# Optimization experiments

Hardware: AMD Instinct MI355X
Metric: run time of the kernel (lower is better)

Reference implementation:

```python
import math
import jax
import jax.numpy as jnp
from jax import lax
import numpy as np

D_MODEL = 1024
BATCH = 4
SEQ = 8192
DEPTH = 2

N_BRANCH = 4
BRANCH_WIDTH = 256
MLA_HEADS = 4
MLA_Q_LORA = 384
MLA_KV_LORA = 128
MLA_NOPE = 64
MLA_ROPE = 32
MLA_V = 64
FNET_GROUPS = 4
FNET_GROUP_DIM = 64
DIFF_HEADS = 4
DIFF_HEAD_DIM = 32
HGRN_HEADS = 4
HGRN_KEY_DIM = 64
HGRN_VAL_DIM = 64
HGRN_CHUNK = 64
D_FF = -(-8 * D_MODEL // (3 * 256)) * 256

ROPE_THETA = 10000.0
Q_BLOCK = 128
EPS = 1e-6

IN_WIDTHS = (
    MLA_Q_LORA,
    MLA_KV_LORA,
    MLA_ROPE,
    FNET_GROUPS * FNET_GROUP_DIM,
    2 * DIFF_HEADS * DIFF_HEAD_DIM,
    2 * DIFF_HEADS * DIFF_HEAD_DIM,
    DIFF_HEADS * 2 * DIFF_HEAD_DIM,
    HGRN_HEADS * HGRN_KEY_DIM,
    HGRN_HEADS * HGRN_VAL_DIM,
    HGRN_HEADS * HGRN_KEY_DIM,
    HGRN_HEADS * HGRN_KEY_DIM,
    HGRN_HEADS * HGRN_VAL_DIM,
    N_BRANCH * D_MODEL,
)
IN_TOTAL = sum(IN_WIDTHS)


def rmsnorm(x, g):
    xf = x.astype(jnp.float32)
    y = xf * lax.rsqrt(jnp.mean(xf * xf, axis=-1, keepdims=True) + EPS)
    return (y * g.astype(jnp.float32)).astype(x.dtype)


def split_cols(z, widths):
    offsets = [int(o) for o in np.cumsum(widths)[:-1]]
    return jnp.split(z, offsets, axis=-1)


def rope_tables(seq_len, dim):
    inv_freq = 1.0 / (ROPE_THETA ** (jnp.arange(0, dim, 2, dtype=jnp.float32) / dim))
    ang = jnp.arange(seq_len, dtype=jnp.float32)[:, None] * inv_freq[None, :]
    return jnp.cos(ang), jnp.sin(ang)


def apply_rope(t, cos, sin):
    tf = t.astype(jnp.float32)
    t1, t2 = jnp.split(tf, 2, axis=-1)
    c = cos[None, :, None, :]
    s = sin[None, :, None, :]
    return jnp.concatenate([t1 * c - t2 * s, t1 * s + t2 * c], axis=-1).astype(t.dtype)


def to_query_blocks(t):
    b, s, h, d = t.shape
    return t.reshape(b, s // Q_BLOCK, Q_BLOCK, h, d).transpose(1, 0, 2, 3, 4)


def from_query_blocks(t):
    nb, b, qb, h, d = t.shape
    return t.transpose(1, 0, 2, 3, 4).reshape(b, nb * qb, h, d)


def block_softmax_attention(q, k, v, scale):
    def one_block(qb):
        s = jnp.einsum('bqhd,bkhd->bhqk', qb, k).astype(jnp.float32) * scale
        p = jax.nn.softmax(s, axis=-1)
        return jnp.einsum('bhqk,bkhd->bqhd', p.astype(v.dtype), v)
    return from_query_blocks(lax.map(one_block, to_query_blocks(q)))


def block_diff_attention(q1, q2, k1, k2, v, lam, scale):
    def one_block(qs):
        qb1, qb2 = qs
        s1 = jnp.einsum('bqhd,bkhd->bhqk', qb1, k1).astype(jnp.float32) * scale
        s2 = jnp.einsum('bqhd,bkhd->bhqk', qb2, k2).astype(jnp.float32) * scale
        p = jax.nn.softmax(s1, axis=-1) - lam * jax.nn.softmax(s2, axis=-1)
        return jnp.einsum('bhqk,bkhd->bqhd', p.astype(v.dtype), v)
    return from_query_blocks(lax.map(one_block, (to_query_blocks(q1), to_query_blocks(q2))))


def mla_mixer(c_q, c_kv, k_rope, g_qa, w_uq, g_kva, w_ukv, g_qn, g_kn, cos, sin):
    b, s, _ = c_q.shape
    qk_dim = MLA_NOPE + MLA_ROPE
    q = (rmsnorm(c_q, g_qa) @ w_uq).reshape(b, s, MLA_HEADS, qk_dim)
    kv = (rmsnorm(c_kv, g_kva) @ w_ukv).reshape(b, s, MLA_HEADS, MLA_NOPE + MLA_V)
    k_nope, v = jnp.split(kv, [MLA_NOPE], axis=-1)
    k_pe = jnp.broadcast_to(k_rope[:, :, None, :], (b, s, MLA_HEADS, MLA_ROPE))
    k = jnp.concatenate([k_nope, k_pe], axis=-1)
    q = rmsnorm(q, g_qn)
    k = rmsnorm(k, g_kn)
    q = jnp.concatenate([q[..., :MLA_NOPE], apply_rope(q[..., MLA_NOPE:], cos, sin)], axis=-1)
    k = jnp.concatenate([k[..., :MLA_NOPE], apply_rope(k[..., MLA_NOPE:], cos, sin)], axis=-1)
    o = block_softmax_attention(q, k, v, qk_dim ** -0.5)
    return o.reshape(b, s, MLA_HEADS * MLA_V)


def fnet_mixer(u):
    b, s, _ = u.shape
    uf = u.astype(jnp.float32).reshape(b, s, FNET_GROUPS, FNET_GROUP_DIM)
    y = jnp.fft.fft2(uf, axes=(1, 3), norm='ortho').real
    return y.reshape(b, s, FNET_GROUPS * FNET_GROUP_DIM).astype(u.dtype)


def diff_mixer(q_in, k_in, v_in, g_qn, g_kn, lq1, lk1, lq2, lk2, g_sub, layer_idx, cos, sin):
    b, s, _ = q_in.shape
    d = DIFF_HEAD_DIM
    q = apply_rope(rmsnorm(q_in.reshape(b, s, 2 * DIFF_HEADS, d), g_qn), cos, sin)
    k = apply_rope(rmsnorm(k_in.reshape(b, s, 2 * DIFF_HEADS, d), g_kn), cos, sin)
    q = q.reshape(b, s, DIFF_HEADS, 2, d)
    k = k.reshape(b, s, DIFF_HEADS, 2, d)
    v = v_in.reshape(b, s, DIFF_HEADS, 2 * d)
    lambda_init = 0.8 - 0.6 * math.exp(-0.3 * layer_idx)
    lam = (jnp.exp(jnp.sum(lq1.astype(jnp.float32) * lk1.astype(jnp.float32)))
           - jnp.exp(jnp.sum(lq2.astype(jnp.float32) * lk2.astype(jnp.float32)))
           + lambda_init)
    o = block_diff_attention(q[:, :, :, 0], q[:, :, :, 1], k[:, :, :, 0], k[:, :, :, 1], v, lam, d ** -0.5)
    o = rmsnorm(o, g_sub) * (1.0 - lambda_init)
    return o.reshape(b, s, DIFF_HEADS * 2 * d)


def hgrn2_chunk_scan(q, k, v, log_f):
    b, s, h, dk = q.shape
    dv = v.shape[-1]
    c = HGRN_CHUNK
    n_chunks = s // c

    def chunks(t):
        return t.reshape(b, n_chunks, c, h, t.shape[-1]).transpose(1, 0, 3, 2, 4)

    lower_tri = jnp.tril(jnp.ones((c, c), dtype=bool))[:, :, None]

    def step(state, inp):
        qc, kc, vc, lc = inp
        cum = jnp.cumsum(lc, axis=2)
        inter = jnp.einsum('bhtk,bhkv->bhtv', qc * jnp.exp(cum), state)
        rel = cum[:, :, :, None, :] - cum[:, :, None, :, :]
        decay = jnp.exp(jnp.where(lower_tri, rel, -jnp.inf))
        scores = jnp.einsum('bhtk,bhtsk,bhsk->bhts', qc, decay, kc)
        intra = jnp.einsum('bhts,bhsv->bhtv', scores, vc)
        last = cum[:, :, -1:, :]
        new_state = (jnp.exp(last[:, :, 0, :])[..., None] * state
                     + jnp.einsum('bhsk,bhsv->bhkv', kc * jnp.exp(last - cum), vc))
        return new_state, inter + intra

    init = jnp.zeros((b, h, dk, dv), jnp.float32)
    _, o = lax.scan(step, init, (chunks(q), chunks(k), chunks(v), chunks(log_f)))
    return o.transpose(1, 0, 3, 2, 4).reshape(b, s, h, dv)


def hgrn2_mixer(q_in, i_in, f_fwd_in, f_bwd_in, g_in, lb_fwd, lb_bwd, g_on):
    b, s, _ = q_in.shape
    h, dk, dv = HGRN_HEADS, HGRN_KEY_DIM, HGRN_VAL_DIM
    q = q_in.astype(jnp.float32).reshape(b, s, h, dk)
    v = i_in.astype(jnp.float32).reshape(b, s, h, dv)

    def forget(z, lb):
        lbh = lb.reshape(h, dk)
        f = lbh + (1.0 - lbh) * jax.nn.sigmoid(z.astype(jnp.float32).reshape(b, s, h, dk))
        return 1.0 - f, jnp.log(f)

    k_f, lf_f = forget(f_fwd_in, lb_fwd)
    k_b, lf_b = forget(f_bwd_in, lb_bwd)
    o_fwd = hgrn2_chunk_scan(q, k_f, v, lf_f)
    o_bwd = jnp.flip(hgrn2_chunk_scan(jnp.flip(q, 1), jnp.flip(k_b, 1), jnp.flip(v, 1), jnp.flip(lf_b, 1)), 1)
    o = rmsnorm(o_fwd + o_bwd, g_on) * jax.nn.sigmoid(g_in.astype(jnp.float32).reshape(b, s, h, dv))
    return o.reshape(b, s, h * dv).astype(q_in.dtype)


def setup_inputs(seed: int = 0) -> dict:
    key = jax.random.key(seed)
    ks = jax.random.split(key, 24)
    L = DEPTH
    qk_m = MLA_NOPE + MLA_ROPE

    def nrm(k, shape, scale):
        return jax.random.normal(k, shape, jnp.float32) * scale

    def gain(k, shape):
        return 1.0 + 0.02 * jax.random.normal(k, shape, jnp.float32)

    return {
        'x': nrm(ks[0], (BATCH, SEQ, D_MODEL), 1.0),
        'ln_mix': gain(ks[1], (L, D_MODEL)),
        'w_in': nrm(ks[2], (L, D_MODEL, IN_TOTAL), D_MODEL ** -0.5),
        'mla_g_qa': gain(ks[3], (L, MLA_Q_LORA)),
        'mla_w_uq': nrm(ks[4], (L, MLA_Q_LORA, MLA_HEADS * qk_m), MLA_Q_LORA ** -0.5),
        'mla_g_kva': gain(ks[5], (L, MLA_KV_LORA)),
        'mla_w_ukv': nrm(ks[6], (L, MLA_KV_LORA, MLA_HEADS * (MLA_NOPE + MLA_V)), MLA_KV_LORA ** -0.5),
        'mla_g_qn': gain(ks[7], (L, qk_m)),
        'mla_g_kn': gain(ks[8], (L, qk_m)),
        'diff_g_qn': gain(ks[9], (L, DIFF_HEAD_DIM)),
        'diff_g_kn': gain(ks[10], (L, DIFF_HEAD_DIM)),
        'diff_lq1': nrm(ks[11], (L, DIFF_HEAD_DIM), 0.1),
        'diff_lk1': nrm(ks[12], (L, DIFF_HEAD_DIM), 0.1),
        'diff_lq2': nrm(ks[13], (L, DIFF_HEAD_DIM), 0.1),
        'diff_lk2': nrm(ks[14], (L, DIFF_HEAD_DIM), 0.1),
        'diff_g_sub': gain(ks[15], (L, 2 * DIFF_HEAD_DIM)),
        'hgrn_lb_logits': nrm(ks[16], (2, L, HGRN_HEADS * HGRN_KEY_DIM), 0.5),
        'hgrn_g_on': gain(ks[17], (L, HGRN_VAL_DIM)),
        'w_branch': nrm(ks[18], (L, N_BRANCH, BRANCH_WIDTH, D_MODEL), BRANCH_WIDTH ** -0.5),
        'w_out': nrm(ks[19], (L, D_MODEL, D_MODEL), D_MODEL ** -0.5),
        'ln_ffn': gain(ks[20], (L, D_MODEL)),
        'w_gate_up': nrm(ks[21], (L, D_MODEL, 2 * D_FF), D_MODEL ** -0.5),
        'w_down': nrm(ks[22], (L, D_FF, D_MODEL), D_FF ** -0.5),
    }


def reference(x, ln_mix, w_in, mla_g_qa, mla_w_uq, mla_g_kva, mla_w_ukv, mla_g_qn, mla_g_kn,
              diff_g_qn, diff_g_kn, diff_lq1, diff_lk1, diff_lq2, diff_lk2, diff_g_sub,
              hgrn_lb_logits, hgrn_g_on, w_branch, w_out, ln_ffn, w_gate_up, w_down):
    seq_len = x.shape[1]
    cos_m, sin_m = rope_tables(seq_len, MLA_ROPE)
    cos_d, sin_d = rope_tables(seq_len, DIFF_HEAD_DIM)
    lb_p = jax.nn.softmax(hgrn_lb_logits.astype(jnp.float32), axis=1)
    lower_bounds = jnp.cumsum(lb_p, axis=1) - lb_p[:, :1]

    for l in range(DEPTH):
        h = rmsnorm(x, ln_mix[l])
        z = h @ w_in[l]
        (c_q, c_kv, k_rope, fnet_in, dq, dk, dv,
         hq, hi, hf_fwd, hf_bwd, hg, gate_logits) = split_cols(z, IN_WIDTHS)

        o_mla = mla_mixer(c_q, c_kv, k_rope, mla_g_qa[l], mla_w_uq[l], mla_g_kva[l], mla_w_ukv[l],
                          mla_g_qn[l], mla_g_kn[l], cos_m, sin_m)
        o_fnet = fnet_mixer(fnet_in)
        o_diff = diff_mixer(dq, dk, dv, diff_g_qn[l], diff_g_kn[l], diff_lq1[l], diff_lk1[l],
                            diff_lq2[l], diff_lk2[l], diff_g_sub[l], l, cos_d, sin_d)
        o_hgrn = hgrn2_mixer(hq, hi, hf_fwd, hf_bwd, hg, lower_bounds[0, l], lower_bounds[1, l],
                             hgrn_g_on[l])

        merged = jnp.zeros_like(x)
        for n, o_branch in enumerate((o_mla, o_fnet, o_diff, o_hgrn)):
            gate = jax.nn.sigmoid(gate_logits[..., n * D_MODEL:(n + 1) * D_MODEL].astype(jnp.float32))
            merged = merged + gate.astype(x.dtype) * (o_branch @ w_branch[l, n])
        x = x + merged @ w_out[l]

        h2 = rmsnorm(x, ln_ffn[l])
        g_part, u_part = jnp.split(h2 @ w_gate_up[l], 2, axis=-1)
        x = x + (jax.nn.silu(g_part) * u_part) @ w_down[l]
    return x
```

## Files before the change

kernel.hip:

```cpp
#include <hip/hip_runtime.h>
#include <hip/hip_cooperative_groups.h>
#include <cstdio>
namespace cg = cooperative_groups;

#ifndef MK_ONE_LAUNCH
#define MK_ONE_LAUNCH 1
#endif

#define DI __device__ __forceinline__
typedef unsigned short u16;
typedef __bf16 bf2_t __attribute__((ext_vector_type(2)));
typedef float f2_t __attribute__((ext_vector_type(2)));
using bf16x8 = __attribute__((ext_vector_type(8))) short;
using s16x4 = __attribute__((ext_vector_type(4))) short;
using f32x16 = __attribute__((ext_vector_type(16))) float;
using u32x4 = __attribute__((ext_vector_type(4))) unsigned;
#define MFMA(a, b, c) __builtin_amdgcn_mfma_f32_32x32x16_bf16((a), (b), (c), 0, 0, 0)

constexpr int T = 32768, SEQ = 8192, ZW = 2336, INW = 6944, DFF = 2816;
constexpr float EPS = 1e-6f;
constexpr float LOG2E = 1.4426950408889634f;

constexpr size_t O_WZ = 0;
constexpr size_t O_WF = O_WZ + 2432ull * 1024 * 2;
// ... 410 lines not shown
  }
  *(uint4*)(KT + k * 72 + w * 16) = pack8(kv);
  *(uint4*)(KT + k * 72 + w * 16 + 8) = pack8(kv + 8);
  *(uint4*)(VT + k * 72 + w * 16) = pack8(vv);
  *(uint4*)(VT + k * 72 + w * 16 + 8) = pack8(vv + 8);
  if (w == 0) DEC[(size_t)item * 64 + k] = expf(total);
  __syncthreads();
  const int mt = w >> 1, nt = w & 1;
  f32x16 acc;
#pragma unroll
  for (int r = 0; r < 16; ++r) acc[r] = 0.f;
#pragma unroll
  for (int ks = 0; ks < 4; ++ks) {
    const bf16x8 a = *(const bf16x8*)(VT + (mt * 32 + l31) * 72 + ks * 16 + hh * 8);
    const bf16x8 bq = *(const bf16x8*)(KT + (nt * 32 + l31) * 72 + ks * 16 + hh * 8);
    acc = MFMA(a, bq, acc);
  }
#pragma unroll
  for (int r = 0; r < 16; ++r) ST[(size_t)item * 4096 + (mt * 32 + crow(r, hh)) * 64 + nt * 32 + l31] = f2bf(acc[r]);
  __syncthreads();
}

DI void hgrn_h2(const Params& p) {
  char* ws = p.ws;
  u16* ST = (u16*)(ws + O_ST);
  const float* DEC = (const float*)(ws + O_DEC);
  for (int pi = bidx() * 256 + tidx(); pi < 32 * 2048; pi += gridDim.x * 256) {
    const int chain = pi >> 11, e2 = pi & 2047, dir = chain & 1;
    const int k = (2 * e2) & 63;
    float s0 = 0.f, s1 = 0.f;
#pragma unroll 8
    for (int c = 0; c < 128; ++c) {
      const int chunk = dir ? 127 - c : c;
      const size_t item = (size_t)chain * 128 + chunk;
      unsigned* ptr = (unsigned*)(ST + item * 4096 + 2 * e2);
      const unsigned u = *ptr;
      const float2 d = *(const float2*)(DEC + item * 64 + k);
      *ptr = pack2(s0, s1);
      s0 = d.x * s0 + bflo(u);
      s1 = d.y * s1 + bfhi(u);
    }
  }
}

DI void hgrn_h3(const Params& p, int l, int item, u16* sm) {
  char* ws = p.ws;
  const u16* Z = (const u16*)(ws + O_Z);
  const u16* ST = (const u16*)(ws + O_ST);
  u16* OH = (u16*)(ws + O_OH);
  const int chunk = item & 127, h = (item >> 7) & 3, b = item >> 9;
  const int tid = tidx(), k = tid & 63, w = tid >> 6, lane = tid & 63, l31 = lane & 31, hh = lane >> 5;
  const size_t tok0 = (size_t)b * 8192 + chunk * 64;
  u16* Q1 = sm;
  u16* Q2 = sm + 64 * 72;
  u16* KT = sm + 2 * 64 * 72;
  u16* VT = sm + 3 * 64 * 72;
  float* tot = (float*)(sm + 4 * 64 * 72);
  float* ssum = tot + 256;
  const int vt = w >> 1, tt = w & 1;
  {
    float vv[16];
#pragma unroll
    for (int j = 0; j < 16; ++j) vv[j] = bf2f(Z[(tok0 + w * 16 + j) * ZW + 1312 + h * 64 + k]);
    *(uint4*)(VT + k * 72 + w * 16) = pack8(vv);
    *(uint4*)(VT + k * 72 + w * 16 + 8) = pack8(vv + 8);
  }
  f32x16 O;
#pragma unroll
  for (int r = 0; r < 16; ++r) O[r] = 0.f;
  for (int dir = 0; dir < 2; ++dir) {
    float cum[16], kk[16], total;
    hgrn_gates(Z + tok0 * ZW + (dir ? 1824 : 1568) + h * 64 + k, hgrn_lb(p, l, dir, h * 64 + k), dir, w, k, tot, cum, kk, total);
    const float ref = 0.5f * total;
#pragma unroll
    for (int j = 0; j < 16; ++j) {
      const int t = w * 16 + j;
      const float q = bf2f(Z[(tok0 + t) * ZW + 1056 + h * 64 + k]);
      Q1[t * 72 + k] = f2bf(q * expf(cum[j] - ref));
      Q2[t * 72 + k] = f2bf(q * expf(cum[j]));
      KT[t * 72 + k] = f2bf(kk[j] * expf(ref - cum[j]));
    }
    __syncthreads();
    const size_t sti = ((size_t)((b * 4 + h) * 2 + dir) * 128 + chunk) * 4096;
#pragma unroll
    for (int sb = 0; sb < 2; ++sb) {
      f32x16 sc;
#pragma unroll
      for (int r = 0; r < 16; ++r) sc[r] = 0.f;
#pragma unroll
      for (int ks = 0; ks < 4; ++ks) {
        const bf16x8 a = *(const bf16x8*)(KT + (sb * 32 + l31) * 72 + ks * 16 + hh * 8);
        const bf16x8 bq = *(const bf16x8*)(Q1 + (tt * 32 + l31) * 72 + ks * 16 + hh * 8);
        sc = MFMA(a, bq, sc);
      }
      const int tcol = tt * 32 + l31;
      float pm[16];
#pragma unroll
      for (int r = 0; r < 16; ++r) {
        const int srow = sb * 32 + crow(r, hh);
        const bool keep = dir ? (srow >= tcol) : (srow <= tcol);
        pm[r] = keep ? sc[r] : 0.f;
      }
#pragma unroll
      for (int ts = 0; ts < 2; ++ts) {
        const uint4 pk = pack8(pm + 8 * ts);
        const bf16x8 pf = __builtin_bit_cast(bf16x8, pk);
        const u16* vp = VT + (vt * 32 + l31) * 72 + sb * 32 + ts * 16 + hh * 4;
        const s16x4 lo = *(const s16x4*)vp;
        const s16x4 hi = *(const s16x4*)(vp + 8);
        const bf16x8 vf = __builtin_shufflevector(lo, hi, 0, 1, 2, 3, 4, 5, 6, 7);
        O = MFMA(vf, pf, O);
      }
    }
#pragma unroll
    for (int ks = 0; ks < 4; ++ks) {
      const bf16x8 a = *(const bf16x8*)(ST + sti + (vt * 32 + l31) * 64 + ks * 16 + hh * 8);
      const bf16x8 bq = *(const bf16x8*)(Q2 + (tt * 32 + l31) * 72 + ks * 16 + hh * 8);
      O = MFMA(a, bq, O);
    }
    __syncthreads();
  }
  float ss = 0.f;
#pragma unroll
  for (int r = 0; r < 16; ++r) ss += O[r] * O[r];
  ss += __shfl_xor(ss, 32);
  if (hh == 0) ssum[vt * 64 + tt * 32 + l31] = ss;
  __syncthreads();
  const float rr = rsqrtf((ssum[tt * 32 + l31] + ssum[64 + tt * 32 + l31]) * (1.f / 64.f) + EPS);
  const size_t tok = tok0 + tt * 32 + l31;
  const float* gon = p.in[17] + l * 64;
#pragma unroll
  for (int i = 0; i < 4; ++i) {
    const int v0 = vt * 32 + 8 * i + 4 * hh;
    const uint2 hg = *(const uint2*)(Z + tok * ZW + 2080 + h * 64 + v0);
    const float g0 = 1.f / (1.f + expf(-bflo(hg.x))), g1 = 1.f / (1.f + expf(-bfhi(hg.x)));
    const float g2 = 1.f / (1.f + expf(-bflo(hg.y))), g3 = 1.f / (1.f + expf(-bfhi(hg.y)));
    uint2 o;
    o.x = pack2(O[4 * i + 0] * rr * gon[v0 + 0] * g0, O[4 * i + 1] * rr * gon[v0 + 1] * g1);
    o.y = pack2(O[4 * i + 2] * rr * gon[v0 + 2] * g2, O[4 * i + 3] * rr * gon[v0 + 3] * g3);
    *(uint2*)(OH + tok * 256 + h * 64 + v0) = o;
  }
  __syncthreads();
}

DI void prep_diff(const Params& p, int l, int blk) {
  char* ws = p.ws;
  const u16* Z = (const u16*)(ws + O_Z);
  const float* rc = (const float*)(ws + O_RC);
  const float* rs = (const float*)(ws + O_RS);
  for (int g = 0; g < 4; ++g) {
    const int isk = g >> 1;
    const int idx = tidx() + 256 * (g & 1);
    const int tl = idx >> 3, j = idx & 7;
    const int tok = blk * 64 + tl, b = tok >> 13, s = tok & 8191;
    const u16* src = Z + (size_t)tok * ZW + (isk ? 800 : 544) + j * 32;
    const float* gain = p.in[isk ? 10 : 9] + l * 32;
    float x[32];
#pragma unroll
    for (int i = 0; i < 4; ++i) unpack8(*(const uint4*)(src + 8 * i), x + 8 * i);
    float ss = 0.f;
#pragma unroll
    for (int i = 0; i < 32; ++i) ss += x[i] * x[i];
    const float r = rsqrtf(ss * (1.f / 32.f) + EPS);
#pragma unroll
    for (int i = 0; i < 32; ++i) x[i] = x[i] * r * gain[i];
    const float sc = isk ? 1.f : 0.17677669529663687f * LOG2E;
#pragma unroll
    for (int i = 0; i < 16; ++i) {
      const float c = rc[s * 16 + i], sn = rs[s * 16 + i];
      const float a = x[i], bb = x[i + 16];
      x[i] = (a * c - bb * sn) * sc;
      x[i + 16] = (a * sn + bb * c) * sc;
    }
    const int hd = j >> 1, mp = j & 1;
    u16* dst = (u16*)(ws + (isk ? O_KD : O_QD)) + ((((size_t)b * 4 + hd) * 2 + mp) * 8192 + s) * 32;
#pragma unroll
    for (int i = 0; i < 4; ++i) *(uint4*)(dst + 8 * i) = pack8(x + 8 * i);
  }
}

DI void prep_mla(const Params& p, int l, int blk) {
  char* ws = p.ws;
  const u16* Z = (const u16*)(ws + O_Z);
  const float* rc = (const float*)(ws + O_RC);
  const float* rs = (const float*)(ws + O_RS);
  const int tl = tidx() >> 2, hd = tidx() & 3;
  const int tok = blk * 64 + tl, b = tok >> 13, s = tok & 8191;
  for (int isk = 0; isk < 2; ++isk) {
    float x[96];
    if (!isk) {
      const u16* src = (const u16*)(ws + O_QRAW) + (size_t)tok * 384 + hd * 96;
#pragma unroll
      for (int i = 0; i < 12; ++i) unpack8(*(const uint4*)(src + 8 * i), x + 8 * i);
    } else {
      const u16* src = (const u16*)(ws + O_KN) + (size_t)tok * 256 + hd * 64;
#pragma unroll
      for (int i = 0; i < 8; ++i) unpack8(*(const uint4*)(src + 8 * i), x + 8 * i);
      const u16* src2 = Z + (size_t)tok * ZW + 512;
#pragma unroll
      for (int i = 0; i < 4; ++i) unpack8(*(const uint4*)(src2 + 8 * i), x + 64 + 8 * i);
    }
    const float* gain = p.in[isk ? 8 : 7] + l * 96;
    float ss = 0.f;
#pragma unroll
    for (int i = 0; i < 96; ++i) ss += x[i] * x[i];
    const float r = rsqrtf(ss * (1.f / 96.f) + EPS);
#pragma unroll
    for (int i = 0; i < 96; ++i) x[i] = x[i] * r * gain[i];
    const float sc = isk ? 1.f : 0.10206207261596575f * LOG2E;
#pragma unroll
    for (int i = 0; i < 64; ++i) x[i] *= sc;
#pragma unroll
    for (int i = 0; i < 16; ++i) {
      const float c = rc[s * 16 + i], sn = rs[s * 16 + i];
      const float a = x[64 + i], bb = x[80 + i];
      x[64 + i] = (a * c - bb * sn) * sc;
      x[80 + i] = (a * sn + bb * c) * sc;
    }
    u16* dst = (u16*)(ws + (isk ? O_KM : O_QM)) + (((size_t)b * 4 + hd) * 8192 + s) * 96;
#pragma unroll
    for (int i = 0; i < 12; ++i) *(uint4*)(dst + 8 * i) = pack8(x + 8 * i);
  }
}

#define SEG_LOOP(it, base, n) \
  _Pragma("unroll 1") for (int it = (int)((bidx() + gridDim.x - ((base) % gridDim.x)) % gridDim.x); it < (n); it += gridDim.x)

DI void ph_c(const Params& p, int l, u16* sm) {
  char* ws = p.ws;
  const u16* Z = (const u16*)(ws + O_Z);
  float* rstd = (float*)((char*)sm + 73728);
  SEG_LOOP(it, 0, 768) {
    const int tn = it % 3, tm = it / 3;
    f32x16 acc[2][2]; zero_acc<2>(acc);
    const u16* A = Z + (size_t)tm * 128 * ZW;
    block_rstd(A, ZW, 384, rstd);
    gemm_ml<2, 1>(A, ZW, (const u16*)(ws + O_WUQ) + (size_t)tn * 128 * 384, 384, 384, acc, sm);
    u16* dst = (u16*)(ws + O_QRAW);
    epi<2>(acc, [&](int m, int n, float v) { dst[(size_t)(tm * 128 + m) * 384 + tn * 128 + n] = f2bf(v * rstd[m]); });
    __syncthreads();
  }
  SEG_LOOP(it, 768, 512) {
    const int tn = it & 1, tm = it >> 1;
    f32x16 acc[2][2]; zero_acc<2>(acc);
    const u16* A = Z + (size_t)tm * 128 * ZW + 384;
    block_rstd(A, ZW, 128, rstd);
    gemm_ml<2, 1>(A, ZW, (const u16*)(ws + O_WKN) + (size_t)tn * 128 * 128, 128, 128, acc, sm);
    u16* dst = (u16*)(ws + O_KN);
    epi<2>(acc, [&](int m, int n, float v) { dst[(size_t)(tm * 128 + m) * 256 + tn * 128 + n] = f2bf(v * rstd[m]); });
    __syncthreads();
  }
  SEG_LOOP(it, 1280, 512) {
    const int tmf = it & 1, nt = it >> 1;
    f32x16 acc[2][2]; zero_acc<2>(acc);
    const u16* B = Z + (size_t)nt * 128 * ZW + 384;
    block_rstd(B, ZW, 128, rstd);
    gemm_ml<2, 1>((const u16*)(ws + O_WV) + (size_t)tmf * 128 * 128, 128, B, ZW, 128, acc, sm);
    u16* dst = (u16*)(ws + O_VMT);
    epi<2>(acc, [&](int m, int n, float v) { dst[(size_t)(tmf * 128 + m) * T + nt * 128 + n] = f2bf(v * rstd[n]); });
    __syncthreads();
  }
  SEG_LOOP(it, 1792, 1024) {
    const int tmE = it & 1, tn = it >> 1;
    f32x16 acc[2][2]; zero_acc<2>(acc);
    gemm_ml<2, 1>((const u16*)(ws + O_E1) + (size_t)tmE * 128 * 128, 128, (const u16*)(ws + O_UT) + (size_t)tn * 128 * 128, 128, 128, acc, sm);
    u16* GT = (u16*)(ws + O_GT);
    const int lane = tidx() & 63, wave = tidx() >> 6, l31 = lane & 31, hh = lane >> 5, wm = wave >> 1, wn = wave & 1;
#pragma unroll
    for (int nt = 0; nt < 2; ++nt)
#pragma unroll
      for (int r = 0; r < 16; ++r) {
        const float re = acc[0][nt][r], im = acc[1][nt][r];
        const int p1 = tmE * 64 + wm * 32 + crow(r, hh);
        const int n = tn * 128 + wn * 64 + nt * 32 + l31;
        const int b = n >> 14, c = (n >> 6) & 255, s2 = n & 63;
        const float fr = (float)(s2 * p1) * (1.f / 8192.f);
        const float cs = __builtin_amdgcn_cosf(fr), sn = __builtin_amdgcn_sinf(fr);
        const float re2 = re * cs + im * sn, im2 = im * cs - re * sn;
        *(unsigned*)(GT + ((((size_t)(b * 128 + p1)) * 256 + c) * 64 + s2) * 2) = pack2(re2, im2);
      }
  }
  SEG_LOOP(it, 2816, 512) { prep_diff(p, l, it); }
  SEG_LOOP(it, 3328, 4096) { hgrn_h1(p, l, it, sm); }
}

DI void ph_d(const Params& p, int l, u16* sm) {
  char* ws = p.ws;
  SEG_LOOP(tn, 0, 1024) {
    f32x16 acc[2][2]; zero_acc<2>(acc);
    gemm_ml<2, 1>((const u16*)(ws + O_E2), 128, (const u16*)(ws + O_GT) + (size_t)tn * 128 * 128, 128, 128, acc, sm);
    u16* OF = (u16*)(ws + O_OF);
    epi<2>(acc, [&](int m, int n, float v) {
      const int sel = m >> 6, p2 = m & 63;
      const int nn = tn * 128 + n;
      const int b = nn >> 15, p1 = (nn >> 8) & 127, c = nn & 255;
      const size_t tok = (size_t)b * 8192 + p1 + 128 * p2;
      OF[tok * 512 + sel * 256 + c] = f2bf(v);
    });
  }
  SEG_LOOP(it, 1024, 512) { prep_mla(p, l, it); }
  hgrn_h2(p);
}

template <int DK, int NMAP>
DI void attn_core(const u16* __restrict__ Qb, const u16* __restrict__ Kb, long mapstride, const u16* __restrict__ VTb, int q0,
                  f32x16 (&O)[NMAP][2], float (&ls)[NMAP], u16* sm) {
  constexpr int KS = DK / 16, KROW = DK + 8, KT_E = NMAP * 64 * KROW, VROW = 68, BUF = KT_E + 64 * VROW;
  constexpr int KCH = 64 * DK / 8 / 256;
  constexpr int CPR = DK / 8;
  const int tid = tidx(), lane = tid & 63, wave = tid >> 6, l31 = lane & 31, hh = lane >> 5;
  bf16x8 qf[NMAP][KS];
  {
    const int query = q0 + wave * 32 + l31;
#pragma unroll
    for (int mp = 0; mp < NMAP; ++mp)
#pragma unroll
      for (int ks = 0; ks < KS; ++ks) qf[mp][ks] = *(const bf16x8*)(Qb + mp * mapstride + (long)query * DK + ks * 16 + hh * 8);
  }
  uint4 rk[NMAP][KCH], rv[2];
#pragma unroll
  for (int mp = 0; mp < NMAP; ++mp) {
    ls[mp] = 0.f;
#pragma unroll
    for (int dt = 0; dt < 2; ++dt)
#pragma unroll
      for (int r = 0; r < 16; ++r) O[mp][dt][r] = 0.f;
  }
  auto gl = [&](int kt) {
#pragma unroll
    for (int mp = 0; mp < NMAP; ++mp)
#pragma unroll
      for (int i = 0; i < KCH; ++i) rk[mp][i] = *(const uint4*)(Kb + mp * mapstride + (long)kt * 64 * DK + (tid + 256 * i) * 8);
#pragma unroll
    for (int i = 0; i < 2; ++i) {
      const int c = tid + 256 * i, d = c >> 3, cc = c & 7;
      rv[i] = *(const uint4*)(VTb + (long)d * T + kt * 64 + cc * 8);
    }
  };
  auto sw = [&](int buf) {
    u16* ks_ = sm + buf * BUF;
    u16* vs_ = ks_ + KT_E;
#pragma unroll
    for (int mp = 0; mp < NMAP; ++mp)
#pragma unroll
      for (int i = 0; i < KCH; ++i) {
        const int c = tid + 256 * i, row = c / CPR, col = c % CPR;
        *(uint4*)(ks_ + (mp * 64 + row) * KROW + col * 8) = rk[mp][i];
      }
#pragma unroll
    for (int i = 0; i < 2; ++i) {
      const int c = tid + 256 * i, d = c >> 3, cc = c & 7;
      uint2* dst = (uint2*)(vs_ + d * VROW + cc * 8);
      dst[0] = make_uint2(rv[i].x, rv[i].y);
      dst[1] = make_uint2(rv[i].z, rv[i].w);
    }
  };
  gl(0);
  sw(0);
  __syncthreads();
  constexpr int NKT = SEQ / 64;
  for (int kt = 0; kt < NKT; ++kt) {
    const int buf = kt & 1;
    if (kt + 1 < NKT) gl(kt + 1);
    const u16* ks_ = sm + buf * BUF;
    const u16* vs_ = ks_ + KT_E;
#pragma unroll
    for (int sb = 0; sb < 2; ++sb) {
      bf16x8 pf[NMAP][2];
#pragma unroll
      for (int mp = 0; mp < NMAP; ++mp) {
        f32x16 s;
#pragma unroll
        for (int r = 0; r < 16; ++r) s[r] = 0.f;
#pragma unroll
        for (int ks = 0; ks < KS; ++ks) {
          const bf16x8 kf = *(const bf16x8*)(ks_ + (mp * 64 + sb * 32 + l31) * KROW + ks * 16 + hh * 8);
          s = MFMA(kf, qf[mp][ks], s);
        }
        float pr[16];
        float a = 0.f;
#pragma unroll
        for (int r = 0; r < 16; ++r) { pr[r] = __builtin_amdgcn_exp2f(s[r]); a += pr[r]; }
        ls[mp] += a;
        pf[mp][0] = __builtin_bit_cast(bf16x8, pack8(pr));
        pf[mp][1] = __builtin_bit_cast(bf16x8, pack8(pr + 8));
      }
#pragma unroll
      for (int ts = 0; ts < 2; ++ts)
#pragma unroll
        for (int dt = 0; dt < 2; ++dt) {
          const u16* vp = vs_ + (dt * 32 + l31) * VROW + sb * 32 + ts * 16 + hh * 4;
          const s16x4 lo = *(const s16x4*)vp;
          const s16x4 hi = *(const s16x4*)(vp + 8);
          const bf16x8 vf = __builtin_shufflevector(lo, hi, 0, 1, 2, 3, 4, 5, 6, 7);
#pragma unroll
          for (int mp = 0; mp < NMAP; ++mp) O[mp][dt] = MFMA(vf, pf[mp][ts], O[mp][dt]);
        }
    }
    if (kt + 1 < NKT) sw(buf ^ 1);
    __syncthreads();
  }
#pragma unroll
  for (int mp = 0; mp < NMAP; ++mp) ls[mp] += __shfl_xor(ls[mp], 32);
}

DI void attn_mla(const Params& p, int l, int id, u16* sm) {
  char* ws = p.ws;
  const int lane = tidx() & 63, wave = tidx() >> 6, l31 = lane & 31, hh = lane >> 5;
  const int bh = id >> 6, qb = id & 63, b = bh >> 2, hd = bh & 3;
  const int q0 = qb * 128;
  const size_t tok = (size_t)b * 8192 + q0 + wave * 32 + l31;
  f32x16 O[1][2];
  float ls[1];
  attn_core<96, 1>((const u16*)(ws + O_QM) + (size_t)bh * 8192 * 96, (const u16*)(ws + O_KM) + (size_t)bh * 8192 * 96, 0,
                   (const u16*)(ws + O_VMT) + (size_t)(hd * 64) * T + (size_t)b * 8192, q0, O, ls, sm);
  const float inv = 1.f / ls[0];
  u16* dst = (u16*)(ws + O_OM) + tok * 256 + hd * 64;
#pragma unroll
  for (int dt = 0; dt < 2; ++dt)
#pragma unroll
    for (int i = 0; i < 4; ++i) {
      uint2 o;
      o.x = pack2(O[0][dt][4 * i] * inv, O[0][dt][4 * i + 1] * inv);
      o.y = pack2(O[0][dt][4 * i + 2] * inv, O[0][dt][4 * i + 3] * inv);
      *(uint2*)(dst + dt * 32 + 8 * i + 4 * hh) = o;
    }
}

DI void attn_diff(const Params& p, int l, int id, u16* sm) {
  char* ws = p.ws;
  const int lane = tidx() & 63, wave = tidx() >> 6, l31 = lane & 31, hh = lane >> 5;
  const int bh = id >> 6, qb = id & 63, b = bh >> 2, hd = bh & 3;
  const int q0 = qb * 128;
  const size_t tok = (size_t)b * 8192 + q0 + wave * 32 + l31;
  f32x16 O[2][2];
  float ls[2];
  attn_core<32, 2>((const u16*)(ws + O_QD) + (size_t)bh * 2 * 8192 * 32, (const u16*)(ws + O_KD) + (size_t)bh * 2 * 8192 * 32,
                   8192 * 32, (const u16*)(ws + O_VDT) + (size_t)(hd * 64) * T + (size_t)b * 8192, q0, O, ls, sm);
  float d1 = 0.f, d2 = 0.f;
  for (int i = 0; i < 32; ++i) {
    d1 += p.in[11][l * 32 + i] * p.in[12][l * 32 + i];
    d2 += p.in[13][l * 32 + i] * p.in[14][l * 32 + i];
  }
  const float lam_init = 0.8f - 0.6f * expf(-0.3f * (float)l);
  const float lam = expf(d1) - expf(d2) + lam_init;
  const float i1 = 1.f / ls[0], i2 = lam / ls[1];
  float ss = 0.f;
#pragma unroll
  for (int dt = 0; dt < 2; ++dt)
#pragma unroll
    for (int r = 0; r < 16; ++r) {
      const float v = O[0][dt][r] * i1 - O[1][dt][r] * i2;
      O[0][dt][r] = v;
      ss += v * v;
    }
  ss += __shfl_xor(ss, 32);
  const float rr = rsqrtf(ss * (1.f / 64.f) + EPS) * (1.f - lam_init);
  const float* gs = p.in[15] + l * 64;
  u16* dst = (u16*)(ws + O_OD) + tok * 256 + hd * 64;
#pragma unroll
  for (int dt = 0; dt < 2; ++dt)
#pragma unroll
    for (int i = 0; i < 4; ++i) {
      const int d0 = dt * 32 + 8 * i + 4 * hh;
      uint2 o;
      o.x = pack2(O[0][dt][4 * i] * rr * gs[d0], O[0][dt][4 * i + 1] * rr * gs[d0 + 1]);
      o.y = pack2(O[0][dt][4 * i + 2] * rr * gs[d0 + 2], O[0][dt][4 * i + 3] * rr * gs[d0 + 3]);
      *(uint2*)(dst + d0) = o;
    }
}

DI void ph_e(const Params& p, int l, u16* sm) {
#ifndef NO_MLA
  SEG_LOOP(it, 0, 1024) {
    const int xcd = it & 7, q = it >> 3, grp = q >> 6, j = q & 63;
    attn_mla(p, l, (grp * 8 + xcd) * 64 + j, sm);
  }
#endif
#ifndef NO_DIFF
  SEG_LOOP(it, 1024, 1024) {
    const int xcd = it & 7, q = it >> 3, grp = q >> 6, j = q & 63;
    attn_diff(p, l, (grp * 8 + xcd) * 64 + j, sm);
  }
#endif
#ifndef NO_H3
  SEG_LOOP(it, 2048, 2048) { hgrn_h3(p, l, it, sm); }
#endif
}

DI void ph_merge(const Params& p, u16* sm) {
  char* ws = p.ws;
  const u16* H = (const u16*)(ws + O_H);
  u16* MG = (u16*)(ws + O_MG);
#pragma unroll 1
  for (int it = bidx(); it < 256 * 8; it += gridDim.x) {
    const int tn = it & 7, tm = it >> 3;
    unsigned mgp[2][2][8];
#pragma unroll
    for (int mt = 0; mt < 2; ++mt)
#pragma unroll
      for (int nt = 0; nt < 2; ++nt)
#pragma unroll
        for (int r = 0; r < 8; ++r) mgp[mt][nt][r] = 0u;
#pragma unroll 1
    for (int n = 0; n < 4; ++n) {
      unsigned bp[2][2][8];
      {
        f32x16 ab[2][2];
        zero_acc<2>(ab);
        const size_t oa = n == 0 ? O_OM : (n == 1 ? O_OF : (n == 2 ? O_OD : O_OH));
        const size_t ob = n == 0 ? O_WB0 : (n == 1 ? O_WB1 : (n == 2 ? O_WB2 : O_WB3));
        const int kn = n == 1 ? 512 : 256;
        gemm_ml<2>((const u16*)(ws + oa) + (size_t)tm * 128 * kn, kn, (const u16*)(ws + ob) + (size_t)tn * 128 * kn, kn, kn, ab, sm);
#pragma unroll
        for (int mt = 0; mt < 2; ++mt)
#pragma unroll
          for (int nt = 0; nt < 2; ++nt)
#pragma unroll
            for (int r = 0; r < 8; ++r) bp[mt][nt][r] = pack2(ab[mt][nt][2 * r], ab[mt][nt][2 * r + 1]);
      }
      f32x16 ag[2][2];
      zero_acc<2>(ag);
      gemm_ml<2, 1>(H + (size_t)tm * 128 * 1024, 1024, (const u16*)(ws + O_WG) + ((size_t)n * 1024 + tn * 128) * 1024, 1024, 1024, ag, sm);
#pragma unroll
      for (int mt = 0; mt < 2; ++mt)
#pragma unroll
        for (int nt = 0; nt < 2; ++nt)
#pragma unroll
          for (int r = 0; r < 8; ++r) {
            const float m0 = bflo(mgp[mt][nt][r]) + sigmoid_fast(ag[mt][nt][2 * r]) * bflo(bp[mt][nt][r]);
            const float m1 = bfhi(mgp[mt][nt][r]) + sigmoid_fast(ag[mt][nt][2 * r + 1]) * bfhi(bp[mt][nt][r]);
            mgp[mt][nt][r] = pack2(m0, m1);
          }
    }
    {
      const int lane = tidx() & 63, wave = tidx() >> 6, l31 = lane & 31, hh = lane >> 5, wm = wave >> 1, wn = wave & 1;
#pragma unroll
      for (int mt = 0; mt < 2; ++mt)
#pragma unroll
        for (int nt = 0; nt < 2; ++nt)
#pragma unroll
          for (int r = 0; r < 8; ++r) {
            const size_t row = (size_t)(tm * 128 + wm * 64 + mt * 32 + crow(2 * r, hh));
            const int col = tn * 128 + wn * 64 + nt * 32 + l31;
            MG[row * 1024 + col] = (u16)(mgp[mt][nt][r] & 0xffffu);
            MG[(row + 1) * 1024 + col] = (u16)(mgp[mt][nt][r] >> 16);
          }
    }
  }
}

DI void ph_resid_gemm(const u16* A, int K, const u16* W, const float* xin, float* xout, u16* sm) {
  for (int it = bidx(); it < 256 * 8; it += gridDim.x) {
    const int tn = it & 7, tm = it >> 3;
    f32x16 acc[2][2];
    zero_acc<2>(acc);
    gemm_ml<2>(A + (size_t)tm * 128 * K, K, W + (size_t)tn * 128 * K, K, K, acc, sm);
    epi<2>(acc, [&](int m, int n, float v) {
      const size_t o = (size_t)(tm * 128 + m) * 1024 + tn * 128 + n;
      xout[o] = xin[o] + v;
    });
  }
}

DI void ph_gateup(const Params& p, u16* sm) {
  char* ws = p.ws;
  const u16* H = (const u16*)(ws + O_H);
  u16* ACT = (u16*)(ws + O_ACT);
  const int lane = tidx() & 63, wave = tidx() >> 6, l31 = lane & 31, hh = lane >> 5, wm = wave >> 1, wn = wave & 1;
  for (int it = bidx(); it < 256 * 44; it += gridDim.x) {
    const int tn = it % 44, tm = it / 44;
    f32x16 acc[2][2];
    zero_acc<2>(acc);
    gemm_ml<2>(H + (size_t)tm * 128 * 1024, 1024, (const u16*)(ws + O_WGU) + (size_t)tn * 128 * 1024, 1024, 1024, acc, sm);
#pragma unroll
    for (int mt = 0; mt < 2; ++mt)
#pragma unroll
      for (int r = 0; r < 16; ++r) {
        const float g = acc[mt][0][r], u = acc[mt][1][r];
        const float a = g * sigmoid_fast(g) * u;
        ACT[(size_t)(tm * 128 + wm * 64 + mt * 32 + crow(r, hh)) * DFF + tn * 64 + wn * 32 + l31] = f2bf(a);
      }
  }
}

constexpr int NPH = 10;
#ifndef LB_MIN
#define LB_MIN 2
#endif

template <bool COOP>
__global__ void __launch_bounds__(256, LB_MIN) mk(Params p, int ph_lo, int ph_hi) {
  __shared__ __attribute__((aligned(16))) u16 sm[SMEM_BYTES / 2];
  char* ws = p.ws;
#ifndef PROBE_MASK
#define PROBE_MASK 0
#endif
  int rr = 0;
  (void)rr;
  for (int ph = ph_lo; ph < ph_hi; ++ph) {
    const int l = ph / NPH, s = ph % NPH;
    const float* xin = l == 0 ? p.in[0] : p.out;
#ifndef ONLY_PHASE
#define ONLY_PHASE -1
#endif
#define PH_ON(x) (ONLY_PHASE < 0 || ONLY_PHASE == (x))
    switch (s) {
      case 0:
        if (!PH_ON(0)) break;
        ph_wprep(p, l);
        ph_rmsnorm(xin, p.in[1] + l * 1024, (u16*)(ws + O_H));
        break;
      case 1: if (PH_ON(1)) ph_inproj(p, sm); break;
      case 2: if (PH_ON(2)) ph_c(p, l, sm); break;
      case 3: if (PH_ON(3)) ph_d(p, l, sm); break;
      case 4: if (PH_ON(4)) ph_e(p, l, sm); break;
      case 5: if (PH_ON(5)) ph_merge(p, sm); break;
      case 6: if (PH_ON(6)) ph_resid_gemm((const u16*)(ws + O_MG), 1024, (const u16*)(ws + O_WO), xin, p.out, sm); break;
      case 7: if (PH_ON(7)) ph_rmsnorm(p.out, p.in[20] + l * 1024, (u16*)(ws + O_H)); break;
      case 8: if (PH_ON(8)) ph_gateup(p, sm); break;
      case 9: if (PH_ON(9)) ph_resid_gemm((const u16*)(ws + O_ACT), DFF, (const u16*)(ws + O_WD), p.out, p.out, sm); break;
    }
    if (COOP) {
      if (ph + 1 < ph_hi) cg::this_grid().sync();
    }
#if PROBE_MASK
    if (COOP && rr == 0 && ph < NPH && ((PROBE_MASK >> ph) & 1)) { rr = 1; --ph; } else rr = 0;
#endif
  }
}

extern "C" void kernel_launch(void* const* d_in, const int* in_sizes, int n_in, void* d_out, int out_size, void* d_ws,
                              size_t ws_size, hipStream_t stream) {
  Params p{};
  for (int i = 0; i < 23; ++i) p.in[i] = (const float*)d_in[i];
  p.out = (float*)d_out;
  p.ws = (char*)d_ws;
  if (ws_size < O_END) fprintf(stderr, "workspace too small: %zu < %zu\n", ws_size, (size_t)O_END);
  static int grid_blocks = 0;
  if (!grid_blocks) {
    int dev = 0, cus = 0, per_cu = 0;
    hipGetDevice(&dev);
    hipDeviceGetAttribute(&cus, hipDeviceAttributeMultiprocessorCount, dev);
#if MK_ONE_LAUNCH
    hipOccupancyMaxActiveBlocksPerMultiprocessor(&per_cu, mk<true>, 256, 0);
#else
    hipOccupancyMaxActiveBlocksPerMultiprocessor(&per_cu, mk<false>, 256, 0);
#endif
    if (per_cu < 1) per_cu = 1;
    if (per_cu > 2) per_cu = 2;
    grid_blocks = cus * per_cu;
  }
#if MK_ONE_LAUNCH
  int lo = 0, hi = 2 * NPH;
  void* args[] = {&p, &lo, &hi};
  hipError_t e = hipLaunchCooperativeKernel((void*)mk<true>, dim3(grid_blocks), dim3(256), args, 0, stream);
  if (e != hipSuccess) fprintf(stderr, "cooperative launch failed: %s (grid %d)\n", hipGetErrorString(e), grid_blocks);
#else
  for (int ph = 0; ph < 2 * NPH; ++ph) mk<false><<<grid_blocks, 256, 0, stream>>>(p, ph, ph + 1);
#endif
}
```

Measured before the change: 8.163 ms.

## Deepen K/V prefetch in MLA attention and reorder gate/branch GEMMs in merge

The attention core now stages K/V tiles through named register structs. For the MLA path it uses a two-tile-deep prefetch with two register sets, so global loads run further ahead of compute; the diff attention keeps single-tile prefetch. The exp-sum reduction is split into four independent accumulators to shorten the dependency chain. In the merge phase, the large gate GEMM runs first with a different gemm variant and its sigmoids are stored packed, then the branch GEMM runs. This changes which intermediate is held in bf16 and adds register pressure from the extra staging set.

```diff
diff --git a/kernel.hip b/kernel.hip
--- a/kernel.hip
+++ b/kernel.hip
@@ -736,7 +736,7 @@
   hgrn_h2(p);
 }
 
-template <int DK, int NMAP>
+template <int DK, int NMAP, int PF>
 DI void attn_core(const u16* __restrict__ Qb, const u16* __restrict__ Kb, long mapstride, const u16* __restrict__ VTb, int q0,
                   f32x16 (&O)[NMAP][2], float (&ls)[NMAP], u16* sm) {
   constexpr int KS = DK / 16, KROW = DK + 8, KT_E = NMAP * 64 * KROW, VROW = 68, BUF = KT_E + 64 * VROW;
@@ -751,7 +751,6 @@
 #pragma unroll
       for (int ks = 0; ks < KS; ++ks) qf[mp][ks] = *(const bf16x8*)(Qb + mp * mapstride + (long)query * DK + ks * 16 + hh * 8);
   }
-  uint4 rk[NMAP][KCH], rv[2];
 #pragma unroll
   for (int mp = 0; mp < NMAP; ++mp) {
     ls[mp] = 0.f;
@@ -760,42 +759,42 @@
 #pragma unroll
       for (int r = 0; r < 16; ++r) O[mp][dt][r] = 0.f;
   }
-  auto gl = [&](int kt) {
-#pragma unroll
-    for (int mp = 0; mp < NMAP; ++mp)
-#pragma unroll
-      for (int i = 0; i < KCH; ++i) rk[mp][i] = *(const uint4*)(Kb + mp * mapstride + (long)kt * 64 * DK + (tid + 256 * i) * 8);
-#pragma unroll
-    for (int i = 0; i < 2; ++i) {
-      const int c = tid + 256 * i, d = c >> 3, cc = c & 7;
-      rv[i] = *(const uint4*)(VTb + (long)d * T + kt * 64 + cc * 8);
-    }
-  };
-  auto sw = [&](int buf) {
-    u16* ks_ = sm + buf * BUF;
-    u16* vs_ = ks_ + KT_E;
-#pragma unroll
-    for (int mp = 0; mp < NMAP; ++mp)
-#pragma unroll
-      for (int i = 0; i < KCH; ++i) {
-        const int c = tid + 256 * i, row = c / CPR, col = c % CPR;
-        *(uint4*)(ks_ + (mp * 64 + row) * KROW + col * 8) = rk[mp][i];
-      }
-#pragma unroll
-    for (int i = 0; i < 2; ++i) {
-      const int c = tid + 256 * i, d = c >> 3, cc = c & 7;
-      uint2* dst = (uint2*)(vs_ + d * VROW + cc * 8);
-      dst[0] = make_uint2(rv[i].x, rv[i].y);
-      dst[1] = make_uint2(rv[i].z, rv[i].w);
-    }
-  };
-  gl(0);
-  sw(0);
-  __syncthreads();
-  constexpr int NKT = SEQ / 64;
-  for (int kt = 0; kt < NKT; ++kt) {
-    const int buf = kt & 1;
-    if (kt + 1 < NKT) gl(kt + 1);
+  constexpr int NK = NMAP * KCH;
+  struct Stg { u32x4 k0, k1, k2, v0, v1; };
+  Stg r0, r1;
+  const u16* gk0 = Kb + (0 / KCH) * mapstride + (tid + 256 * (0 % KCH)) * 8;
+  const u16* gk1 = Kb + (1 / KCH) * mapstride + (tid + 256 * (1 % KCH)) * 8;
+  const u16* gk2 = Kb + ((NK > 2 ? 2 : 0) / KCH) * mapstride + (tid + 256 * ((NK > 2 ? 2 : 0) % KCH)) * 8;
+  const int c0 = tid + 256 * (0 % KCH), c1 = tid + 256 * (1 % KCH), c2 = tid + 256 * ((NK > 2 ? 2 : 0) % KCH);
+  const int lk0 = ((0 / KCH) * 64 + c0 / CPR) * KROW + (c0 % CPR) * 8;
+  const int lk1 = ((1 / KCH) * 64 + c1 / CPR) * KROW + (c1 % CPR) * 8;
+  const int lk2 = (((NK > 2 ? 2 : 0) / KCH) * 64 + c2 / CPR) * KROW + (c2 % CPR) * 8;
+  const u16* gv0 = VTb + (long)(tid >> 3) * T + (tid & 7) * 8;
+  const u16* gv1 = VTb + (long)((tid + 256) >> 3) * T + (tid & 7) * 8;
+  const int lv0 = (tid >> 3) * VROW + (tid & 7) * 8;
+  const int lv1 = ((tid + 256) >> 3) * VROW + (tid & 7) * 8;
+#define AGL(R, kt_)                                              \
+  {                                                              \
+    const long ko = (long)(kt_) * 64 * DK;                       \
+    R.k0 = *(const u32x4*)(gk0 + ko);                            \
+    R.k1 = *(const u32x4*)(gk1 + ko);                            \
+    if (NK > 2) R.k2 = *(const u32x4*)(gk2 + ko);                \
+    R.v0 = *(const u32x4*)(gv0 + (kt_) * 64);                    \
+    R.v1 = *(const u32x4*)(gv1 + (kt_) * 64);                    \
+  }
+#define ASW(R, buf_)                                             \
+  {                                                              \
+    u16* ks_ = sm + (buf_) * BUF;                                \
+    u16* vs_ = ks_ + KT_E;                                       \
+    *(u32x4*)(ks_ + lk0) = R.k0;                                 \
+    *(u32x4*)(ks_ + lk1) = R.k1;                                 \
+    if (NK > 2) *(u32x4*)(ks_ + lk2) = R.k2;                     \
+    *(uint2*)(vs_ + lv0) = make_uint2(R.v0[0], R.v0[1]);         \
+    *(uint2*)(vs_ + lv0 + 4) = make_uint2(R.v0[2], R.v0[3]);     \
+    *(uint2*)(vs_ + lv1) = make_uint2(R.v1[0], R.v1[1]);         \
+    *(uint2*)(vs_ + lv1 + 4) = make_uint2(R.v1[2], R.v1[3]);     \
+  }
+  auto compute = [&](int buf) {
     const u16* ks_ = sm + buf * BUF;
     const u16* vs_ = ks_ + KT_E;
 #pragma unroll
@@ -812,10 +811,15 @@
           s = MFMA(kf, qf[mp][ks], s);
         }
         float pr[16];
-        float a = 0.f;
-#pragma unroll
-        for (int r = 0; r < 16; ++r) { pr[r] = __builtin_amdgcn_exp2f(s[r]); a += pr[r]; }
-        ls[mp] += a;
+        float a0 = 0.f, a1 = 0.f, a2 = 0.f, a3 = 0.f;
+#pragma unroll
+        for (int r = 0; r < 16; r += 4) {
+          pr[r] = __builtin_amdgcn_exp2f(s[r]); a0 += pr[r];
+          pr[r + 1] = __builtin_amdgcn_exp2f(s[r + 1]); a1 += pr[r + 1];
+          pr[r + 2] = __builtin_amdgcn_exp2f(s[r + 2]); a2 += pr[r + 2];
+          pr[r + 3] = __builtin_amdgcn_exp2f(s[r + 3]); a3 += pr[r + 3];
+        }
+        ls[mp] += (a0 + a1) + (a2 + a3);
         pf[mp][0] = __builtin_bit_cast(bf16x8, pack8(pr));
         pf[mp][1] = __builtin_bit_cast(bf16x8, pack8(pr + 8));
       }
@@ -831,9 +835,39 @@
           for (int mp = 0; mp < NMAP; ++mp) O[mp][dt] = MFMA(vf, pf[mp][ts], O[mp][dt]);
         }
     }
-    if (kt + 1 < NKT) sw(buf ^ 1);
+  };
+  constexpr int NKT = SEQ / 64;
+  if (PF == 2) {
+    AGL(r0, 0);
+    AGL(r1, 1);
+    ASW(r0, 0);
     __syncthreads();
-  }
+#pragma unroll 1
+    for (int kt = 0; kt < NKT; kt += 2) {
+      if (kt + 2 < NKT) AGL(r0, kt + 2);
+      compute(0);
+      ASW(r1, 1);
+      __syncthreads();
+      if (kt + 3 < NKT) AGL(r1, kt + 3);
+      compute(1);
+      if (kt + 2 < NKT) ASW(r0, 0);
+      __syncthreads();
+    }
+  } else {
+    AGL(r0, 0);
+    ASW(r0, 0);
+    __syncthreads();
+#pragma unroll 1
+    for (int kt = 0; kt < NKT; ++kt) {
+      const int buf = kt & 1;
+      if (kt + 1 < NKT) AGL(r0, kt + 1);
+      compute(buf);
+      if (kt + 1 < NKT) ASW(r0, buf ^ 1);
+      __syncthreads();
+    }
+  }
+#undef AGL
+#undef ASW
 #pragma unroll
   for (int mp = 0; mp < NMAP; ++mp) ls[mp] += __shfl_xor(ls[mp], 32);
 }
@@ -846,7 +880,7 @@
   const size_t tok = (size_t)b * 8192 + q0 + wave * 32 + l31;
   f32x16 O[1][2];
   float ls[1];
-  attn_core<96, 1>((const u16*)(ws + O_QM) + (size_t)bh * 8192 * 96, (const u16*)(ws + O_KM) + (size_t)bh * 8192 * 96, 0,
+  attn_core<96, 1, 2>((const u16*)(ws + O_QM) + (size_t)bh * 8192 * 96, (const u16*)(ws + O_KM) + (size_t)bh * 8192 * 96, 0,
                    (const u16*)(ws + O_VMT) + (size_t)(hd * 64) * T + (size_t)b * 8192, q0, O, ls, sm);
   const float inv = 1.f / ls[0];
   u16* dst = (u16*)(ws + O_OM) + tok * 256 + hd * 64;
@@ -869,7 +903,7 @@
   const size_t tok = (size_t)b * 8192 + q0 + wave * 32 + l31;
   f32x16 O[2][2];
   float ls[2];
-  attn_core<32, 2>((const u16*)(ws + O_QD) + (size_t)bh * 2 * 8192 * 32, (const u16*)(ws + O_KD) + (size_t)bh * 2 * 8192 * 32,
+  attn_core<32, 2, 1>((const u16*)(ws + O_QD) + (size_t)bh * 2 * 8192 * 32, (const u16*)(ws + O_KD) + (size_t)bh * 2 * 8192 * 32,
                    8192 * 32, (const u16*)(ws + O_VDT) + (size_t)(hd * 64) * T + (size_t)b * 8192, q0, O, ls, sm);
   float d1 = 0.f, d2 = 0.f;
   for (int i = 0; i < 32; ++i) {
@@ -938,32 +972,32 @@
         for (int r = 0; r < 8; ++r) mgp[mt][nt][r] = 0u;
 #pragma unroll 1
     for (int n = 0; n < 4; ++n) {
-      unsigned bp[2][2][8];
+      unsigned gp[2][2][8];
       {
-        f32x16 ab[2][2];
-        zero_acc<2>(ab);
-        const size_t oa = n == 0 ? O_OM : (n == 1 ? O_OF : (n == 2 ? O_OD : O_OH));
-        const size_t ob = n == 0 ? O_WB0 : (n == 1 ? O_WB1 : (n == 2 ? O_WB2 : O_WB3));
-        const int kn = n == 1 ? 512 : 256;
-        gemm_ml<2>((const u16*)(ws + oa) + (size_t)tm * 128 * kn, kn, (const u16*)(ws + ob) + (size_t)tn * 128 * kn, kn, kn, ab, sm);
+        f32x16 ag[2][2];
+        zero_acc<2>(ag);
+        gemm_ml<2, 2>(H + (size_t)tm * 128 * 1024, 1024, (const u16*)(ws + O_WG) + ((size_t)n * 1024 + tn * 128) * 1024, 1024, 1024, ag, sm);
 #pragma unroll
         for (int mt = 0; mt < 2; ++mt)
 #pragma unroll
           for (int nt = 0; nt < 2; ++nt)
 #pragma unroll
-            for (int r = 0; r < 8; ++r) bp[mt][nt][r] = pack2(ab[mt][nt][2 * r], ab[mt][nt][2 * r + 1]);
+            for (int r = 0; r < 8; ++r) gp[mt][nt][r] = pack2(sigmoid_fast(ag[mt][nt][2 * r]), sigmoid_fast(ag[mt][nt][2 * r + 1]));
       }
-      f32x16 ag[2][2];
-      zero_acc<2>(ag);
-      gemm_ml<2, 1>(H + (size_t)tm * 128 * 1024, 1024, (const u16*)(ws + O_WG) + ((size_t)n * 1024 + tn * 128) * 1024, 1024, 1024, ag, sm);
+      f32x16 ab[2][2];
+      zero_acc<2>(ab);
+      const size_t oa = n == 0 ? O_OM : (n == 1 ? O_OF : (n == 2 ? O_OD : O_OH));
+      const size_t ob = n == 0 ? O_WB0 : (n == 1 ? O_WB1 : (n == 2 ? O_WB2 : O_WB3));
+      const int kn = n == 1 ? 512 : 256;
+      gemm_ml<2, 1>((const u16*)(ws + oa) + (size_t)tm * 128 * kn, kn, (const u16*)(ws + ob) + (size_t)tn * 128 * kn, kn, kn, ab, sm);
 #pragma unroll
       for (int mt = 0; mt < 2; ++mt)
 #pragma unroll
         for (int nt = 0; nt < 2; ++nt)
 #pragma unroll
           for (int r = 0; r < 8; ++r) {
-            const float m0 = bflo(mgp[mt][nt][r]) + sigmoid_fast(ag[mt][nt][2 * r]) * bflo(bp[mt][nt][r]);
-            const float m1 = bfhi(mgp[mt][nt][r]) + sigmoid_fast(ag[mt][nt][2 * r + 1]) * bfhi(bp[mt][nt][r]);
+            const float m0 = bflo(mgp[mt][nt][r]) + bflo(gp[mt][nt][r]) * ab[mt][nt][2 * r];
+            const float m1 = bfhi(mgp[mt][nt][r]) + bfhi(gp[mt][nt][r]) * ab[mt][nt][2 * r + 1];
             mgp[mt][nt][r] = pack2(m0, m1);
           }
     }
```

Result: faster. 7.784 ms (-4.7%).
